# Kernel tuning notes

Hardware: AMD Instinct MI355X
Metric: run time of the kernel (lower is better)

## Reference

```python
import jax, jax.numpy as jnp
from jax import lax

D_MODEL = 1024
BATCH = 16
SEQ = 2048
DEPTH = 1
DEC_BATCH = 8
DEC_SEQ = 64
PAST_LEN = 2048

CHUNK = 64
QUERY_BLOCK = 128
MIX_WIDTH = D_MODEL
RET_HEADS = 4
RET_HEAD_DIM = MIX_WIDTH // 2 // RET_HEADS
RET_WIDTH = RET_HEADS * RET_HEAD_DIM
RET_ROPE_THETA = 10000.0
ATT_HEADS = 8
ATT_HEAD_DIM = (MIX_WIDTH - RET_WIDTH) // ATT_HEADS
ATT_WIDTH = ATT_HEADS * ATT_HEAD_DIM
ATT_KV_HEADS = 2
ATT_ROT_DIM = ATT_HEAD_DIM // 4
ATT_ROPE_THETA = 500000.0
IDX_HEADS = 8
IDX_DIM = 64
IDX_ROT_DIM = IDX_DIM // 4
MAX_TOPK = 256
NORM_EPS = 1e-6
SPLIT_SIZES = (RET_WIDTH, RET_WIDTH, RET_WIDTH, RET_WIDTH,
               ATT_WIDTH, ATT_KV_HEADS * ATT_HEAD_DIM, ATT_KV_HEADS * ATT_HEAD_DIM, ATT_WIDTH,
               IDX_HEADS * IDX_DIM, IDX_DIM, IDX_HEADS)
D_IN = sum(SPLIT_SIZES)
SPLIT_POINTS = tuple(sum(SPLIT_SIZES[:i + 1]) for i in range(len(SPLIT_SIZES) - 1))


def rmsnorm(x, g):
    xf = x.astype(jnp.float32)
    r = lax.rsqrt(jnp.mean(xf * xf, axis=-1, keepdims=True) + NORM_EPS)
    return (xf * r).astype(x.dtype) * g


def rope(x, pos, rot_dim, theta):
    half = rot_dim // 2
    inv = jnp.power(theta, -jnp.arange(half, dtype=jnp.float32) / half)
    ang = pos.astype(jnp.float32)[:, None] * inv[None, :]
    cos = jnp.cos(ang)[None, :, None, :].astype(x.dtype)
    sin = jnp.sin(ang)[None, :, None, :].astype(x.dtype)
    x1 = x[..., :half]
    x2 = x[..., half:rot_dim]
    return jnp.concatenate([x1 * cos - x2 * sin, x2 * cos + x1 * sin, x[..., rot_dim:]], axis=-1)


def retention(q, k, v, s0):
    b, t, h, dk = q.shape
    dv = v.shape[-1]
    c = min(t, CHUNK)
    nc = t // c
    log_gamma = jnp.log1p(-jnp.exp2(-5.0 - jnp.arange(h, dtype=jnp.float32)))
    n = jnp.arange(c, dtype=jnp.float32)
    intra = jnp.exp(log_gamma[:, None, None] * jnp.abs(n[:, None] - n[None, :])).astype(q.dtype)
    to_end = jnp.exp(log_gamma[None, :] * (c - 1.0 - n)[:, None]).astype(q.dtype)
    from_start = jnp.exp(log_gamma[None, :] * (n + 1.0)[:, None]).astype(q.dtype)
    chunk_decay = jnp.exp(log_gamma * c)
    qc = q.reshape(b, nc, c, h, dk)
    kc = k.reshape(b, nc, c, h, dk)
    vc = v.reshape(b, nc, c, h, dv)
    scores = jnp.einsum('bcnhd,bcmhd->bchnm', qc, kc) * intra
    out = jnp.einsum('bchnm,bcmhe->bcnhe', scores, vc)
    kv = jnp.einsum('bcmhd,bcmhe->cbhde', kc * to_end[:, :, None], vc).astype(jnp.float32)

    def step(s, kv_c):
        return s * chunk_decay[None, :, None, None] + kv_c, s

    s_final, s_prev = lax.scan(step, s0.astype(jnp.float32), kv)
    out = out + jnp.einsum('bcnhd,cbhde->bcnhe', qc * from_start[:, :, None], s_prev.astype(q.dtype))
    return out.reshape(b, t, h, dv), s_final.astype(q.dtype)


def dsa_attend(q, qi, wi, qpos, k, v, ki, kpos, topk):
    b, nq, _, hd = q.shape
    logits = jax.nn.relu(jnp.einsum('bqhd,bld->bqhl', qi, ki))
    index = jnp.einsum('bqhl,bqh->bql', logits, wi).astype(jnp.float32)
    admissible = (kpos // CHUNK)[None, :] <= (qpos // CHUNK)[:, None]
    index = jnp.where(admissible[None], index, -jnp.inf)
    top_val, sel = lax.top_k(index, topk)
    valid = jnp.isfinite(top_val)
    gather = jax.vmap(lambda rows, idx: rows[idx])
    kg = gather(k, sel)
    vg = gather(v, sel)
    qg = q.reshape(b, nq, ATT_KV_HEADS, ATT_HEADS // ATT_KV_HEADS, hd)
    s = jnp.einsum('bqkgd,bqnkd->bqkgn', qg, kg).astype(jnp.float32) * (hd ** -0.5)
    s = jnp.where(valid[:, :, None, None, :], s, -jnp.inf)
    p = jax.nn.softmax(s, axis=-1).astype(v.dtype)
    o = jnp.einsum('bqkgn,bqnkd->bqkgd', p, vg)
    return o.reshape(b, nq, ATT_WIDTH)


def mixer_layer(x, pos, ret_state, past_k, past_v, past_ki, norm_g, w_in, ret_gn_g, w_out):
    b, t, _ = x.shape
    h = rmsnorm(x, norm_g)
    proj = jnp.einsum('btd,de->bte', h, w_in)
    rq, rk, rv, rg, aq, ak, av, ag, iq, ik, iw = jnp.split(proj, SPLIT_POINTS, axis=-1)

    rq = rope(rq.reshape(b, t, RET_HEADS, RET_HEAD_DIM), pos, RET_HEAD_DIM, RET_ROPE_THETA)
    rk = rope(rk.reshape(b, t, RET_HEADS, RET_HEAD_DIM), pos, RET_HEAD_DIM, RET_ROPE_THETA) * (RET_HEAD_DIM ** -0.5)
    rv = rv.reshape(b, t, RET_HEADS, RET_HEAD_DIM)
    ro, new_ret = retention(rq, rk, rv, ret_state)
    ro = rmsnorm(ro, ret_gn_g.reshape(RET_HEADS, RET_HEAD_DIM)).reshape(b, t, RET_WIDTH) * jax.nn.silu(rg)

    aq = rope(aq.reshape(b, t, ATT_HEADS, ATT_HEAD_DIM), pos, ATT_ROT_DIM, ATT_ROPE_THETA)
    ak = rope(ak.reshape(b, t, ATT_KV_HEADS, ATT_HEAD_DIM), pos, ATT_ROT_DIM, ATT_ROPE_THETA)
    av = av.reshape(b, t, ATT_KV_HEADS, ATT_HEAD_DIM)
    iq = rope(iq.reshape(b, t, IDX_HEADS, IDX_DIM), pos, IDX_ROT_DIM, ATT_ROPE_THETA)
    ik = rope(ik.reshape(b, t, 1, IDX_DIM), pos, IDX_ROT_DIM, ATT_ROPE_THETA)[:, :, 0]
    iw = iw * (IDX_HEADS ** -0.5 * IDX_DIM ** -0.5)

    if past_k is None:
        n_keys = t
        topk = min(MAX_TOPK, n_keys // 4)
        nb = t // QUERY_BLOCK

        def blocks(a):
            return a.reshape((b, nb, QUERY_BLOCK) + a.shape[2:]).swapaxes(0, 1)

        def attend_block(args):
            qb, qib, wib, posb = args
            return dsa_attend(qb, qib, wib, posb, ak, av, ik, pos, topk)

        ao = lax.map(attend_block, (blocks(aq), blocks(iq), blocks(iw), pos.reshape(nb, QUERY_BLOCK)))
        ao = ao.swapaxes(0, 1).reshape(b, t, ATT_WIDTH)
    else:
        n_keys = past_k.shape[1] + t
        topk = min(MAX_TOPK, n_keys // 4)
        k_all = jnp.concatenate([past_k, ak], axis=1)
        v_all = jnp.concatenate([past_v, av], axis=1)
        ki_all = jnp.concatenate([past_ki, ik], axis=1)
        kpos = jnp.arange(n_keys, dtype=jnp.int32)
        ao = dsa_attend(aq, iq, iw, pos, k_all, v_all, ki_all, kpos, topk)
    ao = ao * jax.nn.silu(ag)

    mix = jnp.einsum('bte,ed->btd', jnp.concatenate([ro, ao], axis=-1), w_out)
    return x + mix, new_ret, ak, av, ik


def setup_inputs(seed: int = 0) -> dict:
    key = jax.random.key(seed)
    ks = jax.random.split(key, 11)
    f32 = jnp.float32
    return {
        'x_prompt': jax.random.normal(ks[0], (BATCH, SEQ, D_MODEL), f32),
        'x_sample': jax.random.normal(ks[1], (DEC_BATCH, DEC_SEQ, D_MODEL), f32),
        'state_ret': 0.05 * jax.random.normal(ks[2], (DEPTH, DEC_BATCH, RET_HEADS, RET_HEAD_DIM, RET_HEAD_DIM), f32),
        'cache_k': jax.random.normal(ks[3], (DEPTH, DEC_BATCH, PAST_LEN, ATT_KV_HEADS, ATT_HEAD_DIM), f32),
        'cache_v': jax.random.normal(ks[4], (DEPTH, DEC_BATCH, PAST_LEN, ATT_KV_HEADS, ATT_HEAD_DIM), f32),
        'cache_kidx': jax.random.normal(ks[5], (DEPTH, DEC_BATCH, PAST_LEN, IDX_DIM), f32),
        'norm_g': 1.0 + 0.05 * jax.random.normal(ks[6], (DEPTH, D_MODEL), f32),
        'w_in': jax.random.normal(ks[7], (DEPTH, D_MODEL, D_IN), f32) * (D_MODEL ** -0.5),
        'ret_gn_g': 1.0 + 0.05 * jax.random.normal(ks[8], (DEPTH, RET_WIDTH), f32),
        'w_out': jax.random.normal(ks[9], (DEPTH, MIX_WIDTH, D_MODEL), f32) * (MIX_WIDTH ** -0.5),
        'final_g': 1.0 + 0.05 * jax.random.normal(ks[10], (D_MODEL,), f32),
    }


def reference(x_prompt, x_sample, state_ret, cache_k, cache_v, cache_kidx, norm_g, w_in, ret_gn_g, w_out, final_g):
    pos_p = jnp.arange(x_prompt.shape[1], dtype=jnp.int32)
    pos_s = PAST_LEN + jnp.arange(x_sample.shape[1], dtype=jnp.int32)
    xp = x_prompt
    xs = x_sample
    ret_p, k_p, v_p, ki_p = [], [], [], []
    ret_s, k_s, v_s, ki_s = [], [], [], []
    for l in range(DEPTH):
        zero_state = jnp.zeros((xp.shape[0], RET_HEADS, RET_HEAD_DIM, RET_HEAD_DIM), xp.dtype)
        xp, sp, kp, vp, ip = mixer_layer(xp, pos_p, zero_state, None, None, None,
                                         norm_g[l], w_in[l], ret_gn_g[l], w_out[l])
        xs, ss, kss, vss, iss = mixer_layer(xs, pos_s, state_ret[l], cache_k[l], cache_v[l], cache_kidx[l],
                                            norm_g[l], w_in[l], ret_gn_g[l], w_out[l])
        ret_p.append(sp); k_p.append(kp); v_p.append(vp); ki_p.append(ip)
        ret_s.append(ss); k_s.append(kss); v_s.append(vss); ki_s.append(iss)
    y_prompt = rmsnorm(xp, final_g)
    y_sample = rmsnorm(xs, final_g)
    return (y_prompt, y_sample,
            jnp.stack(ret_p), jnp.stack(k_p), jnp.stack(v_p), jnp.stack(ki_p),
            jnp.stack(ret_s), jnp.stack(k_s), jnp.stack(v_s), jnp.stack(ki_s))
```

## Files before the change

### kernel.hip

```cpp
#include <hip/hip_runtime.h>
#include <hip/hip_cooperative_groups.h>
#include <stdint.h>
#include <cstdio>
namespace cg = cooperative_groups;

typedef __attribute__((ext_vector_type(8))) short bf16x8;
typedef __attribute__((ext_vector_type(4))) short s16x4;
typedef __attribute__((ext_vector_type(16))) float f32x16;
typedef __attribute__((ext_vector_type(4))) float f32x4;
typedef unsigned short u16;
typedef unsigned long long u64;


#define DI __device__ __forceinline__
#define MFMA32(a, b, c) __builtin_amdgcn_mfma_f32_32x32x16_bf16((a), (b), (c), 0, 0, 0)
#define MFMA16(a, b, c) __builtin_amdgcn_mfma_f32_16x16x32_bf16((a), (b), (c), 0, 0, 0)

#define NTOK 33280
#define NPROMPT 32768
#define LDS_BYTES 163840
#define HALF_LDS 81920
#define LAS __attribute__((address_space(3)))
#define KPITCH 2116

// ... 510 lines not shown
      for (int m = 0; m < 4; ++m)
#pragma unroll
        for (int bj = 0; bj < 2; ++bj)
#pragma unroll
          for (int n = 0; n < 2; ++n) acc[ai][bj][m][n] *= rvv[ai][m];
    make_tabs(tc, ts, c0, s0, c16, s16);
    compute<0, 0>(acc, tc, ts, blk0, wc, fq);
    compute<0, 1>(acc, tc, ts, blk1, wc, fq);
    {
      const f32x4 c32 = c16 * c16 - s16 * s16, s32 = 2.f * s16 * c16;
      const f32x4 c64 = c32 * c32 - s32 * s32, s64 = 2.f * s32 * c32;
      const f32x4 c80 = c64 * c16 - s64 * s16, s80 = s64 * c16 + c64 * s16;
      const f32x4 c1 = samp ? tc[0] : tc[3] * c80 - ts[3] * s80, s1 = samp ? ts[0] : ts[3] * c80 + tc[3] * s80;
      make_tabs(tc, ts, c1, s1, c16, s16);
    }
    compute<1, 0>(acc, tc, ts, blk0, wc, fq);
    compute<1, 1>(acc, tc, ts, blk1, wc, fq);
    emit<0, 0>(acc, u, blk0, samp, wr, wc, fr, fq);
    emit<0, 1>(acc, u, blk1, samp, wr, wc, fr, fq);
    emit<1, 0>(acc, u, blk0, samp, wr, wc, fr, fq);
    emit<1, 1>(acc, u, blk1, samp, wr, wc, fr, fq);
  }
};

struct Epi2 {
  Params p; unsigned char* hl;
  DI void operator()(f32x4 (&acc)[2][2][4][2], const pg8::Unit& u, int wr, int wc, int fr, int fq, int re) const {
    u16* z = p.gate();
    const int lane = fr + 16 * fq;
#pragma unroll
    for (int ai = 0; ai < 2; ++ai)
#pragma unroll
      for (int bj = 0; bj < 2; ++bj) {
#pragma unroll
        for (int m = 0; m < 4; ++m)
#pragma unroll
          for (int n = 0; n < 2; ++n)
            *(s16x4*)(hl + hx_w(16 * m + fr, 8 * wc + 4 * n + fq)) = pack4(acc[ai][bj][m][n] * (1.f / REPK));
        EPI_BAR();
        const unsigned R0 = u.pm * 256 + ai * 128 + wr * 64;
        const unsigned cb = u.pn * 256 + bj * 128;
#pragma unroll
        for (int i = 0; i < 4; ++i) {
          const int row = 16 * wc + 4 * i + (lane >> 4), c16 = lane & 15;
          const bf16x8 v = *(const bf16x8*)(hl + hx_r(row, c16));
          *(bf16x8*)(z + (R0 + row) * 1024u + cb + c16 * 8) = v;
        }
        EPI_BAR();
      }
  }
};

DI void ret_kv_item(const Params& p, int item, int tid) {
  const int lane = tid & 63, w = tid >> 6, r = lane & 31, hh = lane >> 5;
  const u16 *kT, *vT; int T, c;
  if (item < 2048) { const int bh = item >> 5; c = item & 31; T = 2048; kT = p.krT() + (size_t)bh * 128 * 2048; vT = p.vrT() + (size_t)bh * 128 * 2048; }
  else { const int bh = item - 2048; c = 0; T = 64; kT = p.krT() + (size_t)64 * 128 * 2048 + (size_t)bh * 128 * 64; vT = p.vrT() + (size_t)64 * 128 * 2048 + (size_t)bh * 128 * 64; }
  const int e0 = (w & 1) * 64, d0 = (w >> 1) * 64;
  f32x16 acc[2][2];
  acc[0][0] = zero16(); acc[0][1] = zero16(); acc[1][0] = zero16(); acc[1][1] = zero16();
#pragma unroll
  for (int ks = 0; ks < 4; ++ks) {
    bf16x8 a0 = ldg8(vT + (size_t)(e0 + r) * T + c * 64 + ks * 16 + hh * 8);
    bf16x8 a1 = ldg8(vT + (size_t)(e0 + 32 + r) * T + c * 64 + ks * 16 + hh * 8);
    bf16x8 b0 = ldg8(kT + (size_t)(d0 + r) * T + c * 64 + ks * 16 + hh * 8);
    bf16x8 b1 = ldg8(kT + (size_t)(d0 + 32 + r) * T + c * 64 + ks * 16 + hh * 8);
    acc[0][0] = MFMA32(a0, b0, acc[0][0]);
    acc[0][1] = MFMA32(a0, b1, acc[0][1]);
    acc[1][0] = MFMA32(a1, b0, acc[1][0]);
    acc[1][1] = MFMA32(a1, b1, acc[1][1]);
  }
  u16* o = (u16*)p.kvT() + (size_t)item * 16384;
#pragma unroll
  for (int a = 0; a < 2; ++a)
#pragma unroll
    for (int b = 0; b < 2; ++b)
#pragma unroll
      for (int i = 0; i < 16; ++i)
        o[(e0 + a * 32 + crow(i, hh)) * 128 + d0 + b * 32 + r] = f2bf(acc[a][b][i]);
}

template <int NS>
DI void select_query(const u16* krow, int nj, int lane, u64* dst) {
  unsigned key[NS];
#pragma unroll
  for (int j = 0; j < NS; ++j) { const unsigned k = krow[j * 64 + lane]; key[j] = (j < nj) ? k : 0u; }
  constexpr int NP = (NS + 1) / 2;
  unsigned pk[NP];
#pragma unroll
  for (int i = 0; i < NP; ++i) pk[i] = key[2 * i] | ((2 * i + 1 < NS ? key[2 * i + 1] : 0u) << 16);
  unsigned prefix = 0;
  int cntp = 0;
  const unsigned ones = 0x00010001u;
  for (int bit = 15; bit >= 0; --bit) {
    const unsigned cand = prefix | (1u << bit);
    const unsigned c1 = cand - 1u;
    const unsigned cv = c1 | (c1 << 16);
    unsigned acc0 = 0, acc1 = 0;
#pragma unroll
    for (int i = 0; i < NP; ++i) {
      unsigned d, m;
      asm("v_pk_sub_u16 %0, %1, %2 clamp" : "=v"(d) : "v"(pk[i]), "v"(cv));
      asm("v_pk_min_u16 %0, %1, %2" : "=v"(m) : "v"(d), "v"(ones));
      if (i & 1) acc1 += m; else acc0 += m;
    }
    const unsigned a = acc0 + acc1;
    const int cnt = wave_sum((int)((a & 0xffffu) + (a >> 16)));
    if (cnt >= 256) { prefix = cand; cntp = cnt; }
    if (cnt == 256) break;
  }
  int wlo = 0, whi = 0;
  if (cntp == 256) {
#pragma unroll
    for (int j = 0; j < NS; ++j) {
      const u64 sm = __ballot(key[j] >= prefix);
      if (lane == j) { wlo = (int)(unsigned)sm; whi = (int)(unsigned)(sm >> 32); }
    }
  } else {
    int cgt = 0;
#pragma unroll
    for (int j = 0; j < NS; ++j) cgt += (key[j] > prefix) ? 1 : 0;
    cgt = wave_sum(cgt);
    const int rneed = 256 - cgt;
    int running = 0;
    const u64 lt = (1ull << lane) - 1ull;
#pragma unroll
    for (int j = 0; j < NS; ++j) {
      const bool eq = key[j] == prefix;
      const u64 em = __ballot(eq);
      const int rank = running + __popcll(em & lt);
      const bool sel = (key[j] > prefix) || (eq && rank < rneed);
      const u64 sm = __ballot(sel);
      if (lane == j) { wlo = (int)(unsigned)sm; whi = (int)(unsigned)(sm >> 32); }
      running += __popcll(em);
    }
  }
  if (lane < nj) dst[lane] = ((u64)(unsigned)whi << 32) | (u64)(unsigned)wlo;
}

DI void idx_item(const Params& p, unsigned char* lds, int tid, bool samp, int b, int grp) {
  const int lane = tid & 63, w = tid >> 6;
  const int t0 = grp * 16;
  int L, g0; const u16* ki;
  if (!samp) { const int c = t0 >> 6; L = (c + 1) * 64; g0 = b * 2048 + t0; ki = p.kiP() + (size_t)b * 2048 * 64; }
  else { L = 2112; g0 = NPROMPT + b * 64 + t0; ki = p.kiS() + (size_t)b * 2112 * 64; }
  const int nj = L >> 6;
  if (L <= 256) {
    for (int qq = 0; qq < 4; ++qq) {
      const int q = w * 4 + qq;
      if (lane < nj) p.maskbits()[(size_t)(g0 + q) * 33 + lane] = ~0ull;
    }
    return;
  }
  u16* keys = (u16*)lds;
#ifndef REPMF
#define REPMF 1
#endif
#ifndef REPSEL
#define REPSEL 1
#endif
#ifndef REPKV
#define REPKV 1
#endif
  for (int rmf = 0; rmf < REPMF; ++rmf) {
    const int qn = lane & 15, quad = lane >> 4;
    bf16x8 qf[8][2];
    float wv[8];
#pragma unroll
    for (int h = 0; h < 8; ++h) {
      qf[h][0] = ldg8(p.qi() + (size_t)(g0 + qn) * 512 + h * 64 + quad * 8);
      qf[h][1] = ldg8(p.qi() + (size_t)(g0 + qn) * 512 + h * 64 + 32 + quad * 8);
      wv[h] = p.wi()[(size_t)(g0 + qn) * 8 + h];
    }
    bf16x8 A0[4], A1[4], N0[4], N1[4];
#pragma unroll
    for (int i = 0; i < 4; ++i) {
      const int kt = w + 4 * i;
      A0[i] = ldg8(ki + (size_t)(kt * 16 + qn) * 64 + quad * 8);
      A1[i] = ldg8(ki + (size_t)(kt * 16 + qn) * 64 + 32 + quad * 8);
    }
    for (int base = 0; base < nj; base += 4) {
#pragma unroll
      for (int i = 0; i < 4; ++i) {
        const int t = min(base + 4 + i, nj - 1);
        const int kt = w + 4 * t;
        N0[i] = ldg8(ki + (size_t)(kt * 16 + qn) * 64 + quad * 8);
        N1[i] = ldg8(ki + (size_t)(kt * 16 + qn) * 64 + 32 + quad * 8);
      }
#pragma unroll
      for (int i = 0; i < 4; ++i) {
        const int t = base + i;
        if (t < nj) {
          const int kt = w + 4 * t;
          float idx[4] = {0.f, 0.f, 0.f, 0.f};
#pragma unroll
          for (int h = 0; h < 8; ++h) {
            f32x4 acc = {0.f, 0.f, 0.f, 0.f};
            acc = MFMA16(A0[i], qf[h][0], acc);
            acc = MFMA16(A1[i], qf[h][1], acc);
#pragma unroll
            for (int e = 0; e < 4; ++e) idx[e] += fmaxf(acc[e], 0.f) * wv[h];
          }
          s16x4 kv;
#pragma unroll
          for (int e = 0; e < 4; ++e) {
            _Float16 hv = (_Float16)idx[e];
            u16 bits = __builtin_bit_cast(u16, hv);
            kv[e] = (short)((bits & 0x8000) ? (u16)~bits : (u16)(bits | 0x8000));
          }
          *(s16x4*)(keys + qn * KPITCH + kt * 16 + quad * 4) = kv;
        }
      }
#pragma unroll
      for (int i = 0; i < 4; ++i) { A0[i] = N0[i]; A1[i] = N1[i]; }
    }
  }
  __syncthreads();
  for (int qq = 0; qq < 4 * REPSEL; ++qq) {
    const int q = w * 4 + (qq & 3);
    const u16* krow = keys + q * KPITCH;
    u64* dst = p.maskbits() + (size_t)(g0 + q) * 33;
    if (nj <= 8) select_query<8>(krow, nj, lane, dst);
    else if (nj <= 16) select_query<16>(krow, nj, lane, dst);
    else if (nj <= 24) select_query<24>(krow, nj, lane, dst);
    else select_query<33>(krow, nj, lane, dst);
  }
  __syncthreads();
}

DI void scan_item(const Params& p, int item, int tid) {
  if (item < 1024) {
    const int bh = item >> 4, slab = item & 15;
    const int idx = slab * 1024 + tid * 4;
    const int h = bh & 3;
    const float cd = exp2f(64.f * log2gamma(h));
    f32x4 s = {0.f, 0.f, 0.f, 0.f};
    s16x4 kraw[2][8];
#pragma unroll
    for (int i = 0; i < 8; ++i) kraw[0][i] = __builtin_nontemporal_load((const s16x4*)((const u16*)p.kvT() + (size_t)(bh * 32 + i) * 16384 + idx));
#pragma unroll
    for (int b8 = 0; b8 < 4; ++b8) {
      if (b8 < 3) {
#pragma unroll
        for (int i = 0; i < 8; ++i) kraw[(b8 + 1) & 1][i] = __builtin_nontemporal_load((const s16x4*)((const u16*)p.kvT() + (size_t)(bh * 32 + (b8 + 1) * 8 + i) * 16384 + idx));
      }
#pragma unroll
      for (int i = 0; i < 8; ++i) {
        __builtin_nontemporal_store(pack4(s), (s16x4*)(p.sprevT() + (size_t)(bh * 32 + b8 * 8 + i) * 16384 + idx));
        f32x4 kv;
#pragma unroll
        for (int j = 0; j < 4; ++j) kv[j] = __uint_as_float(((unsigned)(u16)kraw[b8 & 1][i][j]) << 16);
        s = s * cd + kv;
      }
    }
    const int e = idx >> 7, d = idx & 127;
    float* o = p.out + OUT_STP + (size_t)bh * 16384;
#pragma unroll
    for (int j = 0; j < 4; ++j) o[(d + j) * 128 + e] = s[j];
  } else {
    const int it = item - 1024;
    const int bh = it >> 4, slab = it & 15;
    const int idx = slab * 1024 + tid * 4;
    const int h = bh & 3;
    const float cd = exp2f(64.f * log2gamma(h));
    const int e = idx >> 7, d = idx & 127;
    const float* s0 = p.state_ret + (size_t)bh * 16384;
    f32x4 s;
#pragma unroll
    for (int j = 0; j < 4; ++j) s[j] = s0[(d + j) * 128 + e];
    const size_t base = (size_t)(2048 + bh) * 16384 + idx;
    s16x4 o = pack4(s);
    *(s16x4*)(p.sprevT() + base) = o;
    const s16x4 kk = *(const s16x4*)((const u16*)p.kvT() + base);
    f32x4 kv;
#pragma unroll
    for (int j = 0; j < 4; ++j) kv[j] = __uint_as_float(((unsigned)(u16)kk[j]) << 16);
    s = s * cd + kv;
    float* oo = p.out + OUT_STS + (size_t)bh * 16384;
#pragma unroll
    for (int j = 0; j < 4; ++j) oo[(d + j) * 128 + e] = s[j];
  }
}

DI void attn_item(const Params& p, unsigned char* lds, int tid, bool samp, int b, int c, int kvh, int qh, unsigned char* lds_blk, int tid512) {
  const int lane = tid & 63, w = tid >> 6, r = lane & 31, hh = lane >> 5;
  const int T = samp ? 2112 : 2048;
  const int nkt = samp ? 33 : c + 1;
  const int g0 = (samp ? NPROMPT + b * 64 : b * 2048 + c * 64) + qh * 32;
  const u16* K = samp ? p.kaS() + (size_t)(b * 2 + kvh) * 2112 * 64 : p.kaP() + (size_t)(b * 2 + kvh) * 2048 * 64;
  const u16* VT = samp ? p.vaTS() + (size_t)(b * 2 + kvh) * 64 * 2112 : p.vaTP() + (size_t)(b * 2 + kvh) * 64 * 2048;
  const int head = kvh * 4 + w;
  u16* KV0 = (u16*)(lds_blk + 2 * HALF_LDS - 4 * 9216);
  u64* mL = (u64*)lds;
  {
    u64 mv[5];
#pragma unroll
    for (int i = 0; i < 5; ++i) { const int ix = tid + 256 * i; mv[i] = __builtin_nontemporal_load(p.maskbits() + (size_t)g0 * 33 + (ix < 32 * 33 ? ix : 32 * 33 - 1)); }
#pragma unroll
    for (int i = 0; i < 5; ++i) { const int ix = tid + 256 * i; if (ix < 32 * 33) mL[ix] = mv[i]; }
  }
  bf16x8 qf[4];
#pragma unroll
  for (int ks = 0; ks < 4; ++ks) qf[ks] = ldg8(p.qa() + (size_t)(g0 + r) * 512 + head * 64 + ks * 16 + hh * 8);
  f32x16 O[2];
  O[0] = zero16(); O[1] = zero16();
  float mrun = -1e30f, lrun = 0.f;
  const int lrow = tid512 >> 3, lch = tid512 & 7;
  const int loff = lrow * 72 + lch * 8;
  bf16x8 pk0, pv0, nk0, nv0;
  {
    const bf16x8 k0 = ldg8(K + (size_t)(lrow)*64 + lch * 8), v0 = ldg8(VT + (size_t)(lrow)*T + lch * 8);
    const int t1 = nkt > 1 ? 1 : 0, t2 = nkt > 2 ? 2 : (nkt - 1);
    pk0 = ldg8(K + (size_t)(t1 * 64 + lrow) * 64 + lch * 8); pv0 = ldg8(VT + (size_t)(lrow)*T + t1 * 64 + lch * 8);
    nk0 = ldg8(K + (size_t)(t2 * 64 + lrow) * 64 + lch * 8); nv0 = ldg8(VT + (size_t)(lrow)*T + t2 * 64 + lch * 8);
    *(bf16x8*)(KV0 + loff) = k0;
    *(bf16x8*)(KV0 + 64 * 72 + loff) = v0;
  }
  __syncthreads();
  for (int kt = 0; kt < nkt; ++kt) {
    if (kt + 1 < nkt) {
      u16* nb = KV0 + ((kt + 1) & 1) * (2 * 64 * 72);
      *(bf16x8*)(nb + loff) = pk0;
      *(bf16x8*)(nb + 64 * 72 + loff) = pv0;
    }
    pk0 = nk0; pv0 = nv0;
    {
      const int t3 = (kt + 3 < nkt) ? kt + 3 : nkt - 1;
      nk0 = ldg8(K + (size_t)(t3 * 64 + lrow) * 64 + lch * 8);
      nv0 = ldg8(VT + (size_t)(lrow)*T + t3 * 64 + lch * 8);
    }
    const u16* Ks = KV0 + (kt & 1) * (2 * 64 * 72);
    const u16* Vs = Ks + 64 * 72;
    f32x16 S[2];
#pragma unroll
    for (int st = 0; st < 2; ++st) {
      S[st] = zero16();
#pragma unroll
      for (int ks = 0; ks < 4; ++ks) {
        bf16x8 kf = *(const bf16x8*)(Ks + (st * 32 + r) * 72 + ks * 16 + hh * 8);
        S[st] = MFMA32(kf, qf[ks], S[st]);
      }
    }
    const u64 W = mL[r * 33 + kt];
    const int wl = (int)(((unsigned)W) >> (4 * hh)), wh = (int)(((unsigned)(W >> 32)) >> (4 * hh));
    float mx = fmaxf(S[0][0], S[1][0]);
#pragma unroll
    for (int i = 1; i < 16; ++i) mx = fmaxf(mx, fmaxf(S[0][i], S[1][i]));
    mx = fmaxf(mx, __shfl_xor(mx, 32));
    const float mn = fmaxf(mrun, mx);
    const float alpha = __builtin_amdgcn_exp2f(mrun - mn);
    const bool resc = __any(mn != mrun);
    mrun = mn;
    float ls = 0.f;
#pragma unroll
    for (int st = 0; st < 2; ++st)
#pragma unroll
      for (int i = 0; i < 16; ++i) {
        const int keep = __builtin_amdgcn_sbfe(st ? wh : wl, (i & 3) + 8 * (i >> 2), 1);
        const float pvv = __int_as_float(__float_as_int(__builtin_amdgcn_exp2f(S[st][i] - mn)) & keep);
        S[st][i] = pvv;
        ls += pvv;
      }
    lrun = lrun * alpha + ls;
    if (resc) {
#pragma unroll
      for (int dt = 0; dt < 2; ++dt)
#pragma unroll
        for (int i = 0; i < 16; ++i) O[dt][i] *= alpha;
    }
#pragma unroll
    for (int st = 0; st < 2; ++st)
#pragma unroll
      for (int s2 = 0; s2 < 2; ++s2) {
        bf16x8 pf = pack8(S[st][8 * s2 + 0], S[st][8 * s2 + 1], S[st][8 * s2 + 2], S[st][8 * s2 + 3],
                          S[st][8 * s2 + 4], S[st][8 * s2 + 5], S[st][8 * s2 + 6], S[st][8 * s2 + 7]);
#pragma unroll
        for (int dt = 0; dt < 2; ++dt) {
          s16x4 lo = *(const s16x4*)(Vs + (dt * 32 + r) * 72 + st * 32 + 16 * s2 + 4 * hh);
          s16x4 hi = *(const s16x4*)(Vs + (dt * 32 + r) * 72 + st * 32 + 16 * s2 + 8 + 4 * hh);
          bf16x8 vf = __builtin_shufflevector(lo, hi, 0, 1, 2, 3, 4, 5, 6, 7);
          O[dt] = MFMA32(vf, pf, O[dt]);
        }
      }
    __syncthreads();
  }
  {
    float lt = lrun + __shfl_xor(lrun, 32);
    const float inv = 1.f / fmaxf(lt, 1e-30f);
    const u16* grow = p.gate() + (size_t)(g0 + r) * 1024 + 512 + head * 64;
    u16* mrow = p.mix() + (size_t)(g0 + r) * 1024 + 512 + head * 64;
    s16x4 gvv[2][4];
#pragma unroll
    for (int dt = 0; dt < 2; ++dt)
#pragma unroll
      for (int q4 = 0; q4 < 4; ++q4) gvv[dt][q4] = *(const s16x4*)(grow + dt * 32 + 8 * q4 + 4 * hh);
#pragma unroll
    for (int dt = 0; dt < 2; ++dt)
#pragma unroll
      for (int q4 = 0; q4 < 4; ++q4) {
        const int d = dt * 32 + 8 * q4 + 4 * hh;
        f32x4 of;
#pragma unroll
        for (int j = 0; j < 4; ++j) {
          const float gf = __uint_as_float(((unsigned)(u16)gvv[dt][q4][j]) << 16);
          of[j] = O[dt][q4 * 4 + j] * inv * gf;
        }
        *(s16x4*)(mrow + d) = pack4(of);
      }
  }
  __syncthreads();
}

DI void ret_out_item(const Params& p, unsigned char* lds, int item, int tid) {
  const int lane = tid & 63, w = tid >> 6, r = lane & 31, hh = lane >> 5;
  int bh, c, T, g0; const u16* vT;
  if (item < 2048) { bh = item >> 5; c = item & 31; T = 2048; g0 = (bh >> 2) * 2048 + c * 64; vT = p.vrT() + (size_t)bh * 128 * 2048; }
  else { bh = item - 2048; c = 0; T = 64; g0 = NPROMPT + (bh >> 2) * 64; vT = p.vrT() + (size_t)64 * 128 * 2048 + (size_t)bh * 128 * 64; }
  const int h = bh & 3;
  const float l2g = log2gamma(h);
  const int nt = w & 1, eh = w >> 1;
  const int n = nt * 32 + r;
  const u16* sp = p.sprevT() + (size_t)item * 16384;
  bf16x8 qf[8], kf[8], sf[8];
  s16x4 vlo[2][2][2], vhi[2][2][2];
#pragma unroll
  for (int ks = 0; ks < 8; ++ks) qf[ks] = ldg8(p.qr() + (size_t)(g0 + n) * 512 + h * 128 + ks * 16 + hh * 8);
#pragma unroll
  for (int ks = 0; ks < 8; ++ks) kf[ks] = ldg8(p.kr() + (size_t)(g0 + r) * 512 + h * 128 + ks * 16 + hh * 8);
#pragma unroll
  for (int et = 0; et < 2; ++et)
#pragma unroll
    for (int mt = 0; mt < 2; ++mt)
#pragma unroll
      for (int s2 = 0; s2 < 2; ++s2) {
        const u16* vp = vT + (size_t)((2 * eh + et) * 32 + r) * T + c * 64 + mt * 32 + 16 * s2 + 4 * hh;
        vlo[et][mt][s2] = ldg4(vp); vhi[et][mt][s2] = ldg4(vp + 8);
      }
  __builtin_amdgcn_sched_barrier(0);
  bf16x8 pf[2][2];
#pragma unroll
  for (int mt = 0; mt < 2; ++mt) {
    f32x16 S = zero16();
#pragma unroll
    for (int ks = 0; ks < 8; ++ks) S = MFMA32(kf[ks], qf[ks], S);
    if (mt == 0) {
#pragma unroll
      for (int ks = 0; ks < 8; ++ks) kf[ks] = ldg8(p.kr() + (size_t)(g0 + 32 + r) * 512 + h * 128 + ks * 16 + hh * 8);
#pragma unroll
      for (int ks = 0; ks < 8; ++ks) sf[ks] = ldg8(sp + (size_t)((2 * eh) * 32 + r) * 128 + ks * 16 + hh * 8);
      __builtin_amdgcn_sched_barrier(0);
    }
#pragma unroll
    for (int i = 0; i < 16; ++i) {
      const int m = mt * 32 + crow(i, hh);
      const int dd = n > m ? n - m : m - n;
      S[i] *= exp2f((float)dd * l2g);
    }
    pf[mt][0] = pack8(S[0], S[1], S[2], S[3], S[4], S[5], S[6], S[7]);
    pf[mt][1] = pack8(S[8], S[9], S[10], S[11], S[12], S[13], S[14], S[15]);
  }
  const float fs = exp2f((float)(n + 1) * l2g);
  f32x16 tot[2];
  float ss = 0.f;
#pragma unroll
  for (int et = 0; et < 2; ++et) {
    f32x16 Oi = zero16(), X = zero16();
#pragma unroll
    for (int ks = 0; ks < 8; ++ks) X = MFMA32(sf[ks], qf[ks], X);
    if (et == 0) {
#pragma unroll
      for (int ks = 0; ks < 8; ++ks) sf[ks] = ldg8(sp + (size_t)((2 * eh + 1) * 32 + r) * 128 + ks * 16 + hh * 8);
      __builtin_amdgcn_sched_barrier(0);
    }
#pragma unroll
    for (int mt = 0; mt < 2; ++mt)
#pragma unroll
      for (int s2 = 0; s2 < 2; ++s2) {
        bf16x8 vf = __builtin_shufflevector(vlo[et][mt][s2], vhi[et][mt][s2], 0, 1, 2, 3, 4, 5, 6, 7);
        Oi = MFMA32(vf, pf[mt][s2], Oi);
      }
#pragma unroll
    for (int i = 0; i < 16; ++i) { const float t = Oi[i] + X[i] * fs; tot[et][i] = t; ss += t * t; }
  }
  ss += __shfl_xor(ss, 32);
  float* red = (float*)lds;
  __syncthreads();
  if (hh == 0) red[w * 32 + r] = ss;
  __syncthreads();
  const float tsum = red[w * 32 + r] + red[(w ^ 2) * 32 + r];
  const float rinv = rsqrtf(tsum * (1.f / 128.f) + 1e-6f);
  const u16* grow = p.gate() + (size_t)(g0 + n) * 1024 + h * 128;
  u16* mrow = p.mix() + (size_t)(g0 + n) * 1024 + h * 128;
  s16x4 gvv[2][4];
  f32x4 ggv[2][4];
#pragma unroll
  for (int et = 0; et < 2; ++et)
#pragma unroll
    for (int q4 = 0; q4 < 4; ++q4) {
      const int e = (2 * eh + et) * 32 + 8 * q4 + 4 * hh;
      gvv[et][q4] = *(const s16x4*)(grow + e);
      ggv[et][q4] = *(const f32x4*)(p.ret_gn_g + h * 128 + e);
    }
#pragma unroll
  for (int et = 0; et < 2; ++et)
#pragma unroll
    for (int q4 = 0; q4 < 4; ++q4) {
      const int e = (2 * eh + et) * 32 + 8 * q4 + 4 * hh;
      f32x4 of;
#pragma unroll
      for (int j = 0; j < 4; ++j) {
        const float gf = __uint_as_float(((unsigned)(u16)gvv[et][q4][j]) << 16);
        of[j] = tot[et][q4 * 4 + j] * rinv * ggv[et][q4][j] * gf;
      }
      *(s16x4*)(mrow + e) = pack4(of);
    }
}

DI void phase_final(const Params& p, int tid) {
  const int gt = blockIdx.x * 512 + tid, GT = gridDim.x * 512;
  const int lane = tid & 63;
  for (int row0 = (gt >> 6) * 2; row0 < NTOK; row0 += (GT >> 6) * 2) {
    f32x4 v[2][4];
    s16x4 zz[2][4];
#pragma unroll
    for (int rr = 0; rr < 2; ++rr) {
      const float* xr = xrow(p, row0 + rr);
      const u16* zr = p.gate() + (size_t)(row0 + rr) * 1024;
#pragma unroll
      for (int i = 0; i < 4; ++i) { v[rr][i] = __builtin_nontemporal_load((const f32x4*)(xr + i * 256 + lane * 4)); zz[rr][i] = __builtin_nontemporal_load((const s16x4*)(zr + i * 256 + lane * 4)); }
    }
    f32x4 g[4];
#pragma unroll
    for (int i = 0; i < 4; ++i) g[i] = *(const f32x4*)(p.final_g + i * 256 + lane * 4);
#pragma unroll
    for (int rr = 0; rr < 2; ++rr) {
      float ss = 0.f;
#pragma unroll
      for (int i = 0; i < 4; ++i) {
#pragma unroll
        for (int j = 0; j < 4; ++j) v[rr][i][j] += __uint_as_float(((unsigned)(u16)zz[rr][i][j]) << 16);
        ss += v[rr][i][0] * v[rr][i][0] + v[rr][i][1] * v[rr][i][1] + v[rr][i][2] * v[rr][i][2] + v[rr][i][3] * v[rr][i][3];
      }
#pragma unroll
      for (int o = 32; o >= 1; o >>= 1) ss += __shfl_xor(ss, o);
      const float rv = rsqrtf(ss * (1.f / 1024.f) + 1e-6f);
      float* y = p.out + OUT_Y + (size_t)(row0 + rr) * 1024;
#pragma unroll
      for (int i = 0; i < 4; ++i) __builtin_nontemporal_store(v[rr][i] * rv * g[i], (f32x4*)(y + i * 256 + lane * 4));
    }
  }
}

#ifndef REP0
#define REP0 1
#endif
#ifndef REP1
#define REP1 1
#endif
#ifndef REP2
#define REP2 1
#endif
#ifndef REP3
#define REP3 1
#endif
#ifndef REP4
#define REP4 1
#endif
#ifndef REP5
#define REP5 1
#endif
__global__ void __launch_bounds__(512, 2) fwd_megakernel(Params p) {
  __shared__ __attribute__((aligned(16))) unsigned char lds[LDS_BYTES];
  cg::grid_group grid = cg::this_grid();
  const int wave_id = __builtin_amdgcn_readfirstlane((int)threadIdx.x >> 6);
#define FRESH_TID() int tid = wave_id * 64 + lane_id(); asm volatile("" : "+v"(tid)); const int half = tid >> 8, htid = tid & 255; unsigned char* ldsh = lds + half * HALF_LDS; (void)htid; (void)ldsh;
  if (p.out == nullptr) grid.sync();
  if (wave_id == 0 && lane_id() == 0) (void)xb_add(&p.bar()[XB_XCNT(xb_xcc_id())], 1u);
  for (int rep = 0; rep < REP0; ++rep) {
  { FRESH_TID(); phase_prep(p, tid); }
  xcd_barrier(p.bar(), wave_id);
  }
  for (int rep = 0; rep < REP1; ++rep) {
  {
    FRESH_TID();
    pg8::Gemm g; g.A = p.xb(); g.Bt = p.WtIn(); g.M = NTOK; g.N = 4096; g.K = 1024;
    pg8::StaticOrder S; S.init(g.M, g.N, (int)gridDim.x, (int)blockIdx.x); S.permtab = 0xEFBCD87694105A32ull; S.padtile = 15;
    Epi1 E; E.p = p; E.hl0 = (LAS unsigned char*)lds + pg8::STAGE_BYTES;
    pg8::gemm_phase<Epi1>((LAS unsigned char*)lds, g, S, E, wave_id);
  }
  xcd_barrier(p.bar(), wave_id);
  }
  for (int rep = 0; rep < REP2; ++rep) {
  {
    FRESH_TID();
    for (int it0 = blockIdx.x * 2; it0 < 2080 + 2080; it0 += gridDim.x * 2) {
      const int it = it0 + half;
      int ht = htid; asm volatile("" : "+v"(ht));
      if (it < 2080) {
        const bool samp = it < 32;
        const int j = it - 32;
        const int c = 31 - (j >> 6);
        const int b = samp ? (it >> 2) : ((j & 63) >> 2);
        const int grp = samp ? (it & 3) : (c * 4 + (j & 3));
        idx_item(p, ldsh, ht, samp, b, grp);
      } else { for (int rkv = 0; rkv < REPKV; ++rkv) ret_kv_item(p, it - 2080, ht); }
    }
  }
  xcd_barrier(p.bar(), wave_id);
  }
  for (int rep = 0; rep < REP3; ++rep) {
  {
    FRESH_TID();
    for (int it0 = blockIdx.x * 2; it0 < 1056 + 1536; it0 += gridDim.x * 2) {
      const int it = it0 + half;
      int ht = htid; asm volatile("" : "+v"(ht));
      if (it < 1056) {
        const bool samp = it < 32;
        const int j = it - 32;
        int c = samp ? 0 : 31 - (j >> 6);
        int b = samp ? (it >> 2) : ((j & 63) >> 2);
        int kvh = (it >> 1) & 1;
        if (!samp && gridDim.x == 256) {
          const int jb = (j >> 1) & 255, rnd = j >> 9;
          const int xcd = jb & 7, ii = jb >> 3;
          b = 2 * xcd + (ii & 1); kvh = (ii >> 1) & 1; c = 31 - rnd * 8 - (ii >> 2);
        }
        attn_item(p, ldsh, ht, samp, b, c, kvh, it & 1, lds, tid);
      } else scan_item(p, it - 1056, ht);
    }
  }
  xcd_barrier(p.bar(), wave_id);
  }
  for (int rep = 0; rep < REP4; ++rep) {
  {
    FRESH_TID();
    for (int it0 = blockIdx.x * 2; it0 < 2080 + 1024; it0 += gridDim.x * 2) {
      const int it = it0 + half;
      int ht = htid; asm volatile("" : "+v"(ht));
      if (it < 2080) ret_out_item(p, ldsh, it, ht);
      else {
        const int ia = it - 2080 + 1056;
        const int j = ia - 32;
        int c = 31 - (j >> 6);
        int b = (j & 63) >> 2;
        int kvh = (ia >> 1) & 1;
        if (gridDim.x == 256) {
          const int jb = (j >> 1) & 255, rnd = j >> 9;
          const int xcd = jb & 7, ii = jb >> 3;
          b = 2 * xcd + (ii & 1); kvh = (ii >> 1) & 1; c = 31 - rnd * 8 - (ii >> 2);
        }
        attn_item(p, ldsh, ht, false, b, c, kvh, ia & 1, lds, tid);
      }
    }
  }
  xcd_barrier(p.bar(), wave_id);
  }
  for (int rep = 0; rep < REP5; ++rep) {
  {
    pg8::Gemm g; g.A = p.mix(); g.Bt = p.WtOut(); g.M = NTOK; g.N = 1024; g.K = 1024;
    pg8::StaticOrder S; S.init(g.M, g.N, (int)gridDim.x, (int)blockIdx.x);
    Epi2 E; E.p = p; E.hl = lds + pg8::STAGE_BYTES + (wave_id >> 2) * 16384;
    pg8::gemm_phase<Epi2>((LAS unsigned char*)lds, g, S, E, wave_id);
  }
  xcd_barrier(p.bar(), wave_id);
  }
  { FRESH_TID(); phase_final(p, tid); }
}

extern "C" void kernel_launch(void* const* d_in, const int* in_sizes, int n_in, void* d_out, int out_size, void* d_ws,
                              size_t ws_size, hipStream_t stream) {
  static int grid_blocks = 0;
  if (!grid_blocks) {
    int dev = 0, cus = 0, per_cu = 0;
    (void)hipGetDevice(&dev);
    (void)hipDeviceGetAttribute(&cus, hipDeviceAttributeMultiprocessorCount, dev);
    (void)hipOccupancyMaxActiveBlocksPerMultiprocessor(&per_cu, fwd_megakernel, 512, 0);
    if (per_cu < 1) per_cu = 1;
    if (per_cu > 1) per_cu = 1;
    grid_blocks = cus * per_cu;
  }
  Params p{};
  p.x_p = (const float*)d_in[0]; p.x_s = (const float*)d_in[1]; p.state_ret = (const float*)d_in[2];
  p.cache_k = (const float*)d_in[3]; p.cache_v = (const float*)d_in[4]; p.cache_kidx = (const float*)d_in[5];
  p.norm_g = (const float*)d_in[6]; p.w_in = (const float*)d_in[7]; p.ret_gn_g = (const float*)d_in[8];
  p.w_out = (const float*)d_in[9]; p.final_g = (const float*)d_in[10];
  p.out = (float*)d_out;
  p.ws = (unsigned char*)d_ws;
  (void)hipMemsetAsync((unsigned char*)d_ws + 530573312ull, 0, (size_t)XCD_BAR_WORDS * 4, stream);
  void* args[] = {&p};
  hipError_t e = hipLaunchCooperativeKernel((void*)fwd_megakernel, dim3(grid_blocks), dim3(512), args, 0, stream);
  if (e != hipSuccess) fprintf(stderr, "cooperative launch failed: %s (grid %d)\n", hipGetErrorString(e), grid_blocks);
}
```

Baseline: 1.060 ms.

## Balance indexer and attention work across blocks with static schedule tables

Replaces the round-robin item distribution of the indexer phase with a precomputed per-block table that assigns indexer groups and then retention KV items. The attention phases get a hand-crafted pairing of long and short causal chunks per block, with alternate 8-block groups walking their items in reverse, to even out per-block work and the barrier wait. The gate loads in attention are also hoisted before the K/V loop so their latency is hidden. The schedule is hard-coded for a grid of 256 and relies on exact coverage of all items, which is hard to verify.

```diff
diff --git a/kernel.hip b/kernel.hip
--- a/kernel.hip
+++ b/kernel.hip
@@ -836,6 +836,12 @@
   bf16x8 qf[4];
 #pragma unroll
   for (int ks = 0; ks < 4; ++ks) qf[ks] = ldg8(p.qa() + (size_t)(g0 + r) * 512 + head * 64 + ks * 16 + hh * 8);
+  const u16* grow = p.gate() + (size_t)(g0 + r) * 1024 + 512 + head * 64;
+  s16x4 gvv[2][4];
+#pragma unroll
+  for (int dt = 0; dt < 2; ++dt)
+#pragma unroll
+    for (int q4 = 0; q4 < 4; ++q4) gvv[dt][q4] = *(const s16x4*)(grow + dt * 32 + 8 * q4 + 4 * hh);
   f32x16 O[2];
   O[0] = zero16(); O[1] = zero16();
   float mrun = -1e30f, lrun = 0.f;
@@ -921,13 +927,7 @@
   {
     float lt = lrun + __shfl_xor(lrun, 32);
     const float inv = 1.f / fmaxf(lt, 1e-30f);
-    const u16* grow = p.gate() + (size_t)(g0 + r) * 1024 + 512 + head * 64;
     u16* mrow = p.mix() + (size_t)(g0 + r) * 1024 + 512 + head * 64;
-    s16x4 gvv[2][4];
-#pragma unroll
-    for (int dt = 0; dt < 2; ++dt)
-#pragma unroll
-      for (int q4 = 0; q4 < 4; ++q4) gvv[dt][q4] = *(const s16x4*)(grow + dt * 32 + 8 * q4 + 4 * hh);
 #pragma unroll
     for (int dt = 0; dt < 2; ++dt)
 #pragma unroll
@@ -1084,6 +1084,8 @@
     }
   }
 }
+
+static __device__ const u16 idx_tab[1280] = {32, 16, 80, 65535, 65535, 96, 144, 208, 65535, 65535, 160, 272, 336, 65535, 65535, 224, 400, 464, 65535, 65535, 288, 528, 592, 65535, 65535, 352, 656, 720, 65535, 65535, 416, 784, 848, 65535, 65535, 480, 912, 976, 65535, 65535, 544, 1040, 1104, 65535, 65535, 608, 1168, 1232, 65535, 65535, 672, 1296, 1360, 65535, 65535, 736, 1424, 1488, 65535, 65535, 800, 1552, 1616, 65535, 65535, 864, 1680, 1744, 65535, 65535, 928, 1808, 1872, 65535, 65535, 992, 1936, 2000, 65535, 65535, 31, 17, 15, 3, 67, 95, 81, 79, 131, 195, 159, 145, 143, 259, 323, 223, 209, 207, 387, 451, 287, 273, 271, 515, 579, 351, 337, 335, 643, 707, 415, 401, 399, 771, 835, 479, 465, 463, 899, 963, 543, 529, 527, 1027, 1091, 607, 593, 591, 1155, 1219, 671, 657, 655, 1283, 1347, 735, 721, 719, 1411, 1475, 799, 785, 783, 1539, 1603, 863, 849, 847, 1667, 1731, 927, 913, 911, 1795, 1859, 991, 977, 975, 1923, 1987, 1055, 1041, 1039, 65535, 65535, 1119, 1105, 1103, 65535, 65535, 1183, 1169, 1167, 65535, 65535, 1247, 1233, 1231, 65535, 65535, 1311, 1297, 1295, 65535, 65535, 1375, 1361, 1359, 65535, 65535, 1439, 1425, 1423, 65535, 65535, 1503, 1489, 1487, 65535, 65535, 1567, 1553, 1551, 65535, 65535, 1631, 1617, 1615, 65535, 65535, 1695, 1681, 1679, 65535, 65535, 1759, 1745, 1743, 65535, 65535, 1823, 1809, 1807, 65535, 65535, 1887, 1873, 1871, 65535, 65535, 1951, 1937, 1935, 65535, 65535, 2015, 2001, 1999, 65535, 65535, 30, 18, 14, 1, 65, 94, 82, 78, 129, 193, 158, 146, 142, 257, 321, 222, 210, 206, 385, 449, 286, 274, 270, 513, 577, 350, 338, 334, 641, 705, 414, 402, 398, 769, 833, 478, 466, 462, 897, 961, 542, 530, 526, 1025, 1089, 606, 594, 590, 1153, 1217, 670, 658, 654, 1281, 1345, 734, 722, 718, 1409, 1473, 798, 786, 782, 1537, 1601, 862, 850, 846, 1665, 1729, 926, 914, 910, 1793, 1857, 990, 978, 974, 1921, 1985, 1054, 1042, 1038, 2, 66, 1118, 1106, 1102, 130, 194, 1182, 1170, 1166, 258, 322, 1246, 1234, 1230, 386, 450, 1310, 1298, 1294, 514, 578, 1374, 1362, 1358, 642, 706, 1438, 1426, 1422, 770, 834, 1502, 1490, 1486, 898, 962, 1566, 1554, 1550, 1026, 1090, 1630, 1618, 1614, 1154, 1218, 1694, 1682, 1678, 1282, 1346, 1758, 1746, 1742, 1410, 1474, 1822, 1810, 1806, 1538, 1602, 1886, 1874, 1870, 1666, 1730, 1950, 1938, 1934, 1794, 1858, 2014, 2002, 1998, 1922, 1986, 29, 19, 13, 4, 65535, 93, 83, 77, 68, 65535, 157, 147, 141, 132, 65535, 221, 211, 205, 196, 65535, 285, 275, 269, 260, 65535, 349, 339, 333, 324, 65535, 413, 403, 397, 388, 65535, 477, 467, 461, 452, 65535, 541, 531, 525, 516, 65535, 605, 595, 589, 580, 65535, 669, 659, 653, 644, 65535, 733, 723, 717, 708, 65535, 797, 787, 781, 772, 65535, 861, 851, 845, 836, 65535, 925, 915, 909, 900, 65535, 989, 979, 973, 964, 65535, 1053, 1043, 1037, 0, 64, 1117, 1107, 1101, 128, 192, 1181, 1171, 1165, 256, 320, 1245, 1235, 1229, 384, 448, 1309, 1299, 1293, 512, 576, 1373, 1363, 1357, 640, 704, 1437, 1427, 1421, 768, 832, 1501, 1491, 1485, 896, 960, 1565, 1555, 1549, 1024, 1088, 1629, 1619, 1613, 1152, 1216, 1693, 1683, 1677, 1280, 1344, 1757, 1747, 1741, 1408, 1472, 1821, 1811, 1805, 1536, 1600, 1885, 1875, 1869, 1664, 1728, 1949, 1939, 1933, 1792, 1856, 2013, 2003, 1997, 1920, 1984, 28, 20, 12, 5, 65535, 92, 84, 76, 69, 65535, 156, 148, 140, 133, 65535, 220, 212, 204, 197, 65535, 284, 276, 268, 261, 65535, 348, 340, 332, 325, 65535, 412, 404, 396, 389, 65535, 476, 468, 460, 453, 65535, 540, 532, 524, 517, 65535, 604, 596, 588, 581, 65535, 668, 660, 652, 645, 65535, 732, 724, 716, 709, 65535, 796, 788, 780, 773, 65535, 860, 852, 844, 837, 65535, 924, 916, 908, 901, 65535, 988, 980, 972, 965, 65535, 1052, 1044, 1036, 1028, 65535, 1116, 1108, 1100, 1092, 65535, 1180, 1172, 1164, 1156, 65535, 1244, 1236, 1228, 1220, 65535, 1308, 1300, 1292, 1284, 65535, 1372, 1364, 1356, 1348, 65535, 1436, 1428, 1420, 1412, 65535, 1500, 1492, 1484, 1476, 65535, 1564, 1556, 1548, 1540, 65535, 1628, 1620, 1612, 1604, 65535, 1692, 1684, 1676, 1668, 65535, 1756, 1748, 1740, 1732, 65535, 1820, 1812, 1804, 1796, 65535, 1884, 1876, 1868, 1860, 65535, 1948, 1940, 1932, 1924, 65535, 2012, 2004, 1996, 1988, 65535, 27, 21, 11, 6, 65535, 91, 85, 75, 70, 65535, 155, 149, 139, 134, 65535, 219, 213, 203, 198, 65535, 283, 277, 267, 262, 65535, 347, 341, 331, 326, 65535, 411, 405, 395, 390, 65535, 475, 469, 459, 454, 65535, 539, 533, 523, 518, 65535, 603, 597, 587, 582, 65535, 667, 661, 651, 646, 65535, 731, 725, 715, 710, 65535, 795, 789, 779, 774, 65535, 859, 853, 843, 838, 65535, 923, 917, 907, 902, 65535, 987, 981, 971, 966, 65535, 1051, 1045, 1035, 1029, 65535, 1115, 1109, 1099, 1093, 65535, 1179, 1173, 1163, 1157, 65535, 1243, 1237, 1227, 1221, 65535, 1307, 1301, 1291, 1285, 65535, 1371, 1365, 1355, 1349, 65535, 1435, 1429, 1419, 1413, 65535, 1499, 1493, 1483, 1477, 65535, 1563, 1557, 1547, 1541, 65535, 1627, 1621, 1611, 1605, 65535, 1691, 1685, 1675, 1669, 65535, 1755, 1749, 1739, 1733, 65535, 1819, 1813, 1803, 1797, 65535, 1883, 1877, 1867, 1861, 65535, 1947, 1941, 1931, 1925, 65535, 2011, 2005, 1995, 1989, 65535, 26, 22, 10, 7, 65535, 90, 86, 74, 71, 65535, 154, 150, 138, 135, 65535, 218, 214, 202, 199, 65535, 282, 278, 266, 263, 65535, 346, 342, 330, 327, 65535, 410, 406, 394, 391, 65535, 474, 470, 458, 455, 65535, 538, 534, 522, 519, 65535, 602, 598, 586, 583, 65535, 666, 662, 650, 647, 65535, 730, 726, 714, 711, 65535, 794, 790, 778, 775, 65535, 858, 854, 842, 839, 65535, 922, 918, 906, 903, 65535, 986, 982, 970, 967, 65535, 1050, 1046, 1034, 1030, 65535, 1114, 1110, 1098, 1094, 65535, 1178, 1174, 1162, 1158, 65535, 1242, 1238, 1226, 1222, 65535, 1306, 1302, 1290, 1286, 65535, 1370, 1366, 1354, 1350, 65535, 1434, 1430, 1418, 1414, 65535, 1498, 1494, 1482, 1478, 65535, 1562, 1558, 1546, 1542, 65535, 1626, 1622, 1610, 1606, 65535, 1690, 1686, 1674, 1670, 65535, 1754, 1750, 1738, 1734, 65535, 1818, 1814, 1802, 1798, 65535, 1882, 1878, 1866, 1862, 65535, 1946, 1942, 1930, 1926, 65535, 2010, 2006, 1994, 1990, 65535, 25, 23, 9, 8, 65535, 89, 87, 73, 72, 65535, 153, 151, 137, 136, 65535, 217, 215, 201, 200, 65535, 281, 279, 265, 264, 65535, 345, 343, 329, 328, 65535, 409, 407, 393, 392, 65535, 473, 471, 457, 456, 65535, 537, 535, 521, 520, 65535, 601, 599, 585, 584, 65535, 665, 663, 649, 648, 65535, 729, 727, 713, 712, 65535, 793, 791, 777, 776, 65535, 857, 855, 841, 840, 65535, 921, 919, 905, 904, 65535, 985, 983, 969, 968, 65535, 1049, 1047, 1033, 1031, 65535, 1113, 1111, 1097, 1095, 65535, 1177, 1175, 1161, 1159, 65535, 1241, 1239, 1225, 1223, 65535, 1305, 1303, 1289, 1287, 65535, 1369, 1367, 1353, 1351, 65535, 1433, 1431, 1417, 1415, 65535, 1497, 1495, 1481, 1479, 65535, 1561, 1559, 1545, 1543, 65535, 1625, 1623, 1609, 1607, 65535, 1689, 1687, 1673, 1671, 65535, 1753, 1751, 1737, 1735, 65535, 1817, 1815, 1801, 1799, 65535, 1881, 1879, 1865, 1863, 65535, 1945, 1943, 1929, 1927, 65535, 2009, 2007, 1993, 1991, 65535, 24, 88, 1032, 65535, 65535, 152, 216, 1096, 65535, 65535, 280, 344, 1160, 65535, 65535, 408, 472, 1224, 65535, 65535, 536, 600, 1288, 65535, 65535, 664, 728, 1352, 65535, 65535, 792, 856, 1416, 65535, 65535, 920, 984, 1480, 65535, 65535, 1048, 1112, 1544, 65535, 65535, 1176, 1240, 1608, 65535, 65535, 1304, 1368, 1672, 65535, 65535, 1432, 1496, 1736, 65535, 65535, 1560, 1624, 1800, 65535, 65535, 1688, 1752, 1864, 65535, 65535, 1816, 1880, 1928, 65535, 65535, 1944, 2008, 1992, 65535, 65535};
 
 #ifndef REP0
 #define REP0 1
@@ -1127,6 +1129,21 @@
   for (int rep = 0; rep < REP2; ++rep) {
   {
     FRESH_TID();
+    if (gridDim.x == 256) {
+      for (int k = 0; k < 5; ++k) {
+        const unsigned ent = idx_tab[blockIdx.x * 5 + k];
+        if (ent == 0xFFFFu) continue;
+        int ht = htid; asm volatile("" : "+v"(ht));
+        const int code = (int)(ent & 63u), pr = (int)(ent >> 6);
+        const bool samp = (code == 32);
+        const int b = pr >> 1, sub = 2 * (pr & 1) + half;
+        idx_item(p, ldsh, ht, samp, b, samp ? sub : code * 4 + sub);
+      }
+      for (int it0 = blockIdx.x * 2; it0 < 2080; it0 += gridDim.x * 2) {
+        int ht = htid; asm volatile("" : "+v"(ht));
+        ret_kv_item(p, it0 + half, ht);
+      }
+    } else
     for (int it0 = blockIdx.x * 2; it0 < 2080 + 2080; it0 += gridDim.x * 2) {
       const int it = it0 + half;
       int ht = htid; asm volatile("" : "+v"(ht));
@@ -1145,19 +1162,32 @@
   for (int rep = 0; rep < REP3; ++rep) {
   {
     FRESH_TID();
-    for (int it0 = blockIdx.x * 2; it0 < 1056 + 1536; it0 += gridDim.x * 2) {
+    const int nit3 = ((1056 + 1536) - (int)blockIdx.x * 2 + (int)gridDim.x * 2 - 1) / ((int)gridDim.x * 2);
+    const bool rev3 = ((blockIdx.x >> 3) & 1) != 0;
+    for (int kk = 0; kk < nit3; ++kk) {
+      const int it0 = (int)blockIdx.x * 2 + (rev3 ? nit3 - 1 - kk : kk) * (int)gridDim.x * 2;
+
       const int it = it0 + half;
       int ht = htid; asm volatile("" : "+v"(ht));
       if (it < 1056) {
-        const bool samp = it < 32;
+        bool samp = it < 32;
         const int j = it - 32;
         int c = samp ? 0 : 31 - (j >> 6);
         int b = samp ? (it >> 2) : ((j & 63) >> 2);
         int kvh = (it >> 1) & 1;
-        if (!samp && gridDim.x == 256) {
-          const int jb = (j >> 1) & 255, rnd = j >> 9;
-          const int xcd = jb & 7, ii = jb >> 3;
-          b = 2 * xcd + (ii & 1); kvh = (ii >> 1) & 1; c = 31 - rnd * 8 - (ii >> 2);
+        if (gridDim.x == 256) {
+          const int blk = (int)blockIdx.x, k = it0 >> 9, x = blk & 7;
+          int q;
+          samp = false;
+          if (blk < 16) { const int s = blk >> 3; c = (k < 2) ? 16 : 17; q = (k < 2) ? s + 2 * k : s; }
+          else {
+            const int m = (blk - 16) >> 3, cls = m >> 2;
+            q = m & 3;
+            if (cls < 7) c = (k == 0) ? 31 - cls : 18 + cls;
+            else if (k == 0) { samp = true; c = 0; }
+            else { c = 17; q += 2; }
+          }
+          if (samp) { b = x; kvh = q & 1; } else { b = 2 * x + (q & 1); kvh = q >> 1; }
         }
         attn_item(p, ldsh, ht, samp, b, c, kvh, it & 1, lds, tid);
       } else scan_item(p, it - 1056, ht);
@@ -1168,7 +1198,11 @@
   for (int rep = 0; rep < REP4; ++rep) {
   {
     FRESH_TID();
-    for (int it0 = blockIdx.x * 2; it0 < 2080 + 1024; it0 += gridDim.x * 2) {
+    const int nit4 = ((2080 + 1024) - (int)blockIdx.x * 2 + (int)gridDim.x * 2 - 1) / ((int)gridDim.x * 2);
+    const bool rev4 = ((blockIdx.x >> 3) & 1) != 0;
+    for (int kk = 0; kk < nit4; ++kk) {
+      const int it0 = (int)blockIdx.x * 2 + (rev4 ? nit4 - 1 - kk : kk) * (int)gridDim.x * 2;
+
       const int it = it0 + half;
       int ht = htid; asm volatile("" : "+v"(ht));
       if (it < 2080) ret_out_item(p, ldsh, it, ht);
@@ -1179,9 +1213,18 @@
         int b = (j & 63) >> 2;
         int kvh = (ia >> 1) & 1;
         if (gridDim.x == 256) {
-          const int jb = (j >> 1) & 255, rnd = j >> 9;
-          const int xcd = jb & 7, ii = jb >> 3;
-          b = 2 * xcd + (ii & 1); kvh = (ii >> 1) & 1; c = 31 - rnd * 8 - (ii >> 2);
+          const int blk = (int)blockIdx.x, k = it0 >> 9, x = blk & 7;
+          int q;
+          if (blk < 16) { q = blk >> 3; c = (k == 5) ? 9 : 0; }
+          else {
+            const int m = (blk - 16) >> 3, cls = m >> 2;
+            const bool first = (k == 4);
+            q = m & 3;
+            if (cls < 6) c = first ? 15 - cls : 1 + cls;
+            else if (cls == 6) c = first ? 8 : 7;
+            else { c = first ? 9 : 0; q += 2; }
+          }
+          b = 2 * x + (q & 1); kvh = q >> 1;
         }
         attn_item(p, ldsh, ht, false, b, c, kvh, ia & 1, lds, tid);
       }
```

Measured after the change: 1.012 ms. 1.05x faster.
